# Performance work log

Measured on AMD Instinct MI355X. Metric: run time of the kernel, lower is better.

Reference implementation:

```python
import math
import jax
import jax.numpy as jnp
from jax import lax

D_MODEL = 1024
BATCH = 4
SEQ = 4096
DEPTH = 2

GRID_W = 64
CTX_LEN = 256
EPS = 1e-6
N_MOD = 6

MLA_HEADS = 4
Q_LORA = 256
KV_LORA = 128
QK_NOPE = 64
QK_ROPE = 32
V_HEAD = 64
MLA_WIDTH = MLA_HEADS * V_HEAD
MLA_SCALE = (QK_NOPE + QK_ROPE) ** -0.5
ROPE_THETA = 10000.0
Q_BLOCK = 128

SC_WIDTH = 256
SC_KERNEL = 3

SSD_HEADS = 8
SSD_HEAD_DIM = 64
SSD_WIDTH = SSD_HEADS * SSD_HEAD_DIM
SSD_GROUPS = 2
SSD_STATE = 64
SSD_CONV = 3
SSD_CHUNK = 128
SSD_GN = SSD_GROUPS * SSD_STATE
SSD_XBC = SSD_WIDTH + 2 * SSD_GN

D_MIX = MLA_WIDTH + SC_WIDTH + SSD_WIDTH
IN_MLA = Q_LORA + KV_LORA + QK_ROPE
IN_SC = 3 * SC_WIDTH
IN_SSD = SSD_WIDTH + SSD_XBC + 2 * SSD_HEADS
D_IN = IN_MLA + IN_SC + IN_SSD
D_FF = 4 * D_MODEL


def _rms_norm(x, g):
    xf = x.astype(jnp.float32)
    y = xf * lax.rsqrt(jnp.mean(xf * xf, axis=-1, keepdims=True) + EPS)
    return (y * g.astype(jnp.float32)).astype(x.dtype)


def _modulate(h, shift, scale):
    return h * (1 + scale) + shift


def _dwconv(x, w):
    k = w.shape[0]
    return lax.conv_general_dilated(
        x, w[:, None, :].astype(x.dtype), window_strides=(1,),
        padding=[(k // 2, k // 2)], dimension_numbers=('NWC', 'WIO', 'NWC'),
        feature_group_count=x.shape[-1])


def _axial_rope_tables(rows):
    half = QK_ROPE // 2
    inv_freq = ROPE_THETA ** (-jnp.arange(0, half, 2, dtype=jnp.float32) / half)
    row = jnp.repeat(jnp.arange(rows, dtype=jnp.float32), GRID_W)
    col = jnp.tile(jnp.arange(GRID_W, dtype=jnp.float32), rows)
    ang_r = row[:, None] * inv_freq
    ang_c = col[:, None] * inv_freq
    ang = jnp.concatenate([ang_r, ang_r, ang_c, ang_c], axis=-1)
    return jnp.cos(ang), jnp.sin(ang)


def _apply_rope(x, cos, sin):
    xf = x.astype(jnp.float32)
    a, b, c, d = jnp.split(xf, 4, axis=-1)
    rot = jnp.concatenate([-b, a, -d, c], axis=-1)
    return (xf * cos + rot * sin).astype(x.dtype)


def _split_in(u):
    return u[..., :IN_MLA], u[..., IN_MLA:IN_MLA + IN_SC], u[..., IN_MLA + IN_SC:]


def _mla_kv(u, kv_g, w_ukv, rope):
    b, l, _ = u.shape
    ckv = _rms_norm(u[..., Q_LORA:Q_LORA + KV_LORA], kv_g)
    kv = (ckv @ w_ukv).reshape(b, l, MLA_HEADS, QK_NOPE + V_HEAD)
    k_nope, v = kv[..., :QK_NOPE], kv[..., QK_NOPE:]
    k_rope = u[..., Q_LORA + KV_LORA:]
    if rope is not None:
        k_rope = _apply_rope(k_rope, rope[0], rope[1])
    k_rope = jnp.broadcast_to(k_rope[:, :, None, :], (b, l, MLA_HEADS, QK_ROPE))
    return jnp.concatenate([k_nope, k_rope], axis=-1), v


def _mla_q(u, q_g, w_uq, rope):
    b, l, _ = u.shape
    cq = _rms_norm(u[..., :Q_LORA], q_g)
    q = (cq @ w_uq).reshape(b, l, MLA_HEADS, QK_NOPE + QK_ROPE)
    if rope is not None:
        q_rope = _apply_rope(q[..., QK_NOPE:], rope[0][:, None, :], rope[1][:, None, :])
        q = jnp.concatenate([q[..., :QK_NOPE], q_rope], axis=-1)
    return q


def _softmax_attend(q, k, v):
    s = jnp.einsum('bqhd,bkhd->bhqk', q, k).astype(jnp.float32) * MLA_SCALE
    p = jax.nn.softmax(s, axis=-1).astype(v.dtype)
    return jnp.einsum('bhqk,bkhd->bqhd', p, v)


def _blocked_attention(q, k, v):
    b, l, h, d = q.shape
    nb = l // Q_BLOCK
    qb = q.reshape(b, nb, Q_BLOCK, h, d).transpose(1, 0, 2, 3, 4)
    o = lax.map(lambda qi: _softmax_attend(qi, k, v), qb)
    return o.transpose(1, 0, 2, 3, 4).reshape(b, l, h * V_HEAD)


def _short_conv(u, w):
    gate_b, gate_c, val = jnp.split(u, 3, axis=-1)
    return gate_b * _dwconv(gate_c * val, w)


def _segsum_exp(cs):
    t = cs.shape[-1]
    diff = cs[..., :, None] - cs[..., None, :]
    mask = jnp.tril(jnp.ones((t, t), dtype=bool))
    return jnp.exp(jnp.where(mask, diff, -jnp.inf))


def _ssd_chunked(xs, dt, a, bm, cm, h0):
    b, l, h, p = xs.shape
    nc = l // SSD_CHUNK
    rep = h // SSD_GROUPS
    f32 = jnp.float32
    xdt = (xs.astype(f32) * dt[..., None]).reshape(b, nc, SSD_CHUNK, h, p)
    bc = jnp.repeat(bm.astype(f32), rep, axis=2).reshape(b, nc, SSD_CHUNK, h, SSD_STATE)
    cc = jnp.repeat(cm.astype(f32), rep, axis=2).reshape(b, nc, SSD_CHUNK, h, SSD_STATE)
    la = (dt * a).reshape(b, nc, SSD_CHUNK, h).transpose(0, 3, 1, 2)
    cs = jnp.cumsum(la, axis=-1)
    scores = jnp.einsum('bclhn,bcshn->bhcls', cc, bc) * _segsum_exp(cs)
    y_diag = jnp.einsum('bhcls,bcshp->bclhp', scores, xdt)
    decay_states = jnp.exp(cs[..., -1:] - cs).transpose(0, 2, 3, 1)
    states = jnp.einsum('bclhn,bclhp->bchpn', bc, xdt * decay_states[..., None])
    states = jnp.concatenate([h0[:, None], states], axis=1)
    chunk_tot = jnp.pad(cs[..., -1], ((0, 0), (0, 0), (1, 0)))
    decay_chunk = _segsum_exp(jnp.cumsum(chunk_tot, axis=-1))
    new_states = jnp.einsum('bhzc,bchpn->bzhpn', decay_chunk, states)
    state_decay = jnp.exp(cs).transpose(0, 2, 3, 1)[..., None]
    y_off = jnp.einsum('bclhn,bchpn->bclhp', cc, new_states[:, :-1]) * state_decay
    y = (y_diag + y_off).reshape(b, l, h, p)
    return y, new_states[:, -1]


def _ssd_prepare(u, conv_w, conv_b, dt_bias):
    b, l, _ = u.shape
    z = u[..., :SSD_WIDTH]
    xbc = jax.nn.silu(_dwconv(u[..., SSD_WIDTH:SSD_WIDTH + SSD_XBC], conv_w) + conv_b)
    xs = xbc[..., :SSD_WIDTH].reshape(b, l, SSD_HEADS, SSD_HEAD_DIM)
    bm = xbc[..., SSD_WIDTH:SSD_WIDTH + SSD_GN].reshape(b, l, SSD_GROUPS, SSD_STATE)
    cm = xbc[..., SSD_WIDTH + SSD_GN:].reshape(b, l, SSD_GROUPS, SSD_STATE)
    dt_raw = u[..., SSD_WIDTH + SSD_XBC:].reshape(b, l, 2, SSD_HEADS).astype(jnp.float32)
    dt = jax.nn.softplus(dt_raw + dt_bias.astype(jnp.float32))
    return z, xs, bm, cm, dt


def _bidir_ssd(xs, bm, cm, dt, a, h0):
    flip = lambda t: jnp.flip(t, axis=1)
    xs2 = jnp.stack([xs, flip(xs)])
    bm2 = jnp.stack([bm, flip(bm)])
    cm2 = jnp.stack([cm, flip(cm)])
    dt2 = jnp.stack([dt[:, :, 0], flip(dt[:, :, 1])])
    y2, h_final = jax.vmap(_ssd_chunked)(xs2, dt2, a, bm2, cm2, h0)
    return y2[0] + flip(y2[1]), h_final


def _ssd_output(y, xs, z, d_skip, norm_g):
    b, l = z.shape[0], z.shape[1]
    y = (y + d_skip.astype(jnp.float32)[:, None] * xs.astype(jnp.float32)).reshape(b, l, SSD_WIDTH)
    g = (y * jax.nn.silu(z.astype(jnp.float32))).reshape(b, l, SSD_GROUPS, SSD_WIDTH // SSD_GROUPS)
    g = g * lax.rsqrt(jnp.mean(g * g, axis=-1, keepdims=True) + EPS)
    return (g.reshape(b, l, SSD_WIDTH) * norm_g.astype(jnp.float32)).astype(z.dtype)


def _ffn_sublayer(x, shift, scale, gate, p):
    h = _modulate(_rms_norm(x, p['g_pre_ffn']), shift, scale)
    f = jnp.square(jax.nn.relu(h @ p['w_ff1'])) @ p['w_ff2']
    return x + gate * _rms_norm(f, p['g_post_ffn'])


def _layer(x, xc, mod, mod_c, rope, need_ctx, p):
    sh1, sc1, g1, sh2, sc2, g2 = jnp.split(mod[:, None, :], N_MOD, axis=-1)
    csh1, csc1, cg1, csh2, csc2, cg2 = jnp.split(mod_c, N_MOD, axis=-1)
    bsz, lc = xc.shape[0], xc.shape[1]

    h = _modulate(_rms_norm(x, p['g_pre_mix']), sh1, sc1)
    hc = _modulate(_rms_norm(xc, p['g_pre_mix']), csh1, csc1)
    ua, us, um = _split_in(h @ p['w_in'])
    uca, ucs, ucm = _split_in(hc @ p['w_in'])

    k, v = _mla_kv(ua, p['mla_kv_norm'], p['w_ukv'], rope)
    kc, vc = _mla_kv(uca, p['mla_kv_norm'], p['w_ukv'], None)
    q = _mla_q(ua, p['mla_q_norm'], p['w_uq'], rope)
    y_att = _blocked_attention(q, jnp.concatenate([kc, k], axis=1), jnp.concatenate([vc, v], axis=1))

    y_sc = _short_conv(us, p['sc_conv_w'])

    a = -jnp.exp(p['ssd_a_log'].astype(jnp.float32))
    zc, xsc, bmc, cmc, dtc = _ssd_prepare(ucm, p['ssd_conv_w'], p['ssd_conv_b'], p['ssd_dt_bias'])
    z, xs, bm, cm, dt = _ssd_prepare(um, p['ssd_conv_w'], p['ssd_conv_b'], p['ssd_dt_bias'])
    h0 = jnp.zeros((2, bsz, SSD_HEADS, SSD_HEAD_DIM, SSD_STATE), jnp.float32)
    yc_scan, h_ctx = _bidir_ssd(xsc, bmc, cmc, dtc, a, h0)
    y_scan, _ = _bidir_ssd(xs, bm, cm, dt, a, h_ctx)
    y_ssd = _ssd_output(y_scan, xs, z, p['ssd_d'], p['ssd_norm'])

    y = jnp.concatenate([y_att, y_sc, y_ssd], axis=-1) @ p['w_out']
    x = x + g1 * _rms_norm(y, p['g_post_mix'])
    x = _ffn_sublayer(x, sh2, sc2, g2, p)

    if need_ctx:
        qc = _mla_q(uca, p['mla_q_norm'], p['w_uq'], None)
        yc_att = _softmax_attend(qc, kc, vc).reshape(bsz, lc, MLA_WIDTH)
        yc_sc = _short_conv(ucs, p['sc_conv_w'])
        yc_ssd = _ssd_output(yc_scan, xsc, zc, p['ssd_d'], p['ssd_norm'])
        yc = jnp.concatenate([yc_att, yc_sc, yc_ssd], axis=-1) @ p['w_out']
        xc = xc + cg1 * _rms_norm(yc, p['g_post_mix'])
        xc = _ffn_sublayer(xc, csh2, csc2, cg2, p)
    return x, xc


def setup_inputs(seed: int = 0) -> dict:
    key = jax.random.key(seed)
    k = jax.random.split(key, 25)
    f32 = jnp.float32
    L = DEPTH

    def nrm(i, shape, scale):
        return jax.random.normal(k[i], shape, f32) * scale

    def gain(i, shape):
        return 1.0 + 0.1 * jax.random.normal(k[i], shape, f32)

    dt0 = jnp.exp(jax.random.uniform(k[16], (L, 2, SSD_HEADS), f32, math.log(1e-3), math.log(1e-1)))
    return {
        'x': nrm(0, (BATCH, SEQ, D_MODEL), 1.0),
        'c': nrm(1, (BATCH, D_MODEL), 1.0),
        'ctx': nrm(2, (BATCH, CTX_LEN, D_MODEL), 1.0),
        'c_ctx': nrm(3, (D_MODEL,), 1.0),
        'w_mod': nrm(4, (L, D_MODEL, N_MOD * D_MODEL), 0.5 * D_MODEL ** -0.5),
        'b_mod': nrm(5, (L, N_MOD * D_MODEL), 0.02),
        'g_pre_mix': gain(6, (L, D_MODEL)),
        'w_in': nrm(7, (L, D_MODEL, D_IN), D_MODEL ** -0.5),
        'mla_q_norm': gain(8, (L, Q_LORA)),
        'w_uq': nrm(9, (L, Q_LORA, MLA_HEADS * (QK_NOPE + QK_ROPE)), Q_LORA ** -0.5),
        'mla_kv_norm': gain(10, (L, KV_LORA)),
        'w_ukv': nrm(11, (L, KV_LORA, MLA_HEADS * (QK_NOPE + V_HEAD)), KV_LORA ** -0.5),
        'sc_conv_w': nrm(12, (L, SC_KERNEL, SC_WIDTH), SC_KERNEL ** -0.5),
        'ssd_conv_w': nrm(13, (L, SSD_CONV, SSD_XBC), SSD_CONV ** -0.5),
        'ssd_conv_b': nrm(14, (L, SSD_XBC), 0.02),
        'ssd_a_log': jnp.log(jax.random.uniform(k[15], (L, 2, SSD_HEADS), f32, 1.0, 16.0)),
        'ssd_dt_bias': dt0 + jnp.log(-jnp.expm1(-dt0)),
        'ssd_d': gain(17, (L, SSD_HEADS)),
# ... rest of the reference not shown
```

## Files before the change

kernel.hip:

```cpp
#include <hip/hip_runtime.h>
#include <hip/hip_cooperative_groups.h>
#include <stdint.h>
#include <stdio.h>
namespace cg = cooperative_groups;

#ifndef MEGA
#define MEGA 1
#endif
#ifndef REP_GEMM
#define REP_GEMM 1
#endif
#ifndef REP_ATT
#define REP_ATT 1
#endif
#ifndef REP_SSD
#define REP_SSD 1
#endif

typedef unsigned short bf16_t;
using bf16x8 = __attribute__((ext_vector_type(8))) short;
using s16x4  = __attribute__((ext_vector_type(4))) short;
using f32x4  = __attribute__((ext_vector_type(4))) float;
using f32x16 = __attribute__((ext_vector_type(16))) float;
using u32x4  = __attribute__((ext_vector_type(4))) unsigned;
// ... 109 lines not shown
#pragma unroll
    for (int jj = 0; jj < 4; ++jj) o[jj] = pack2(tile[(kc * 8 + 2 * jj) * 65 + nn], tile[(kc * 8 + 2 * jj + 1) * 65 + nn]);
    *(u32x4*)(wt + (size_t)(n0 + nn) * K + k0 + kc * 8) = o;
  }
  __syncthreads();
}

DI void modgemv_item(const Params& p, int layer, int ct, char* smem) {
  float* s = (float*)smem;
  float* red = s + 5 * 1024;
  const int tid = ltid(), w = tid >> 6, lane = tid & 63;
  for (int i = tid; i < 5 * 1024; i += 256) {
    int bb = i >> 10, k = i & 1023;
    float v = bb < 4 ? p.c[bb * 1024 + k] : p.c_ctx[k];
    s[i] = silu_f(v);
  }
  __syncthreads();
  const float* wm = p.w_mod + (size_t)layer * 1024 * 6144;
  const int n = ct * 64 + lane;
  float acc[5] = {0.f, 0.f, 0.f, 0.f, 0.f};
#pragma unroll 16
  for (int k = w * 256; k < w * 256 + 256; ++k) {
    float wv = wm[(size_t)k * 6144 + n];
#pragma unroll
    for (int bb = 0; bb < 5; ++bb) acc[bb] += s[bb * 1024 + k] * wv;
  }
#pragma unroll
  for (int bb = 0; bb < 5; ++bb) red[(w * 5 + bb) * 64 + lane] = acc[bb];
  __syncthreads();
  for (int i = tid; i < 320; i += 256) {
    int bb = i >> 6, ln = i & 63;
    float v = red[(0 * 5 + bb) * 64 + ln] + red[(1 * 5 + bb) * 64 + ln] + red[(2 * 5 + bb) * 64 + ln] + red[(3 * 5 + bb) * 64 + ln];
    int nn = ct * 64 + ln;
    v += p.b_mod[layer * 6144 + nn];
    ((float*)(p.ws + OFF_MOD))[(size_t)(layer * 5 + bb) * 6144 + nn] = v;
  }
  __syncthreads();
}

DI void phase_prep0(const Params& p, int bid, int nb, char* smem) {
  constexpr int PER = 2984;
  for (int it = bid; it < 192 + 2 * PER; it += nb) {
    if (it < 192) { modgemv_item(p, it / 96, it % 96, smem); continue; }
    int layer = (it - 192) / PER, j = (it - 192) % PER;
    if (j < 640) transpose_item(p.w_in + (size_t)layer * 1024 * DIN, nullptr, 0, wt_ptr(p, layer, WT_IN), 1024, DIN, j / 40, j % 40, smem);
    else if ((j -= 640) < 24) transpose_item(p.w_uq + (size_t)layer * 256 * 384, p.q_norm + layer * 256, 0, wt_ptr(p, layer, WT_UQ), 256, 384, j / 6, j % 6, smem);
    else if ((j -= 24) < 16) transpose_item(p.w_ukv + (size_t)layer * 128 * 512, p.kv_norm + layer * 128, 0, wt_ptr(p, layer, WT_UKV), 128, 512, j / 8, j % 8, smem);
    else if ((j -= 16) < 256) transpose_item(p.w_out + (size_t)layer * 1024 * 1024, p.ssd_norm + layer * 512, 512, wt_ptr(p, layer, WT_OUT), 1024, 1024, j / 16, j % 16, smem);
    else if ((j -= 256) < 1024) transpose_item(p.w_ff1 + (size_t)layer * 1024 * 4096, nullptr, 0, wt_ptr(p, layer, WT_FF1), 1024, 4096, j / 64, j % 64, smem);
    else { j -= 1024; transpose_item(p.w_ff2 + (size_t)layer * 4096 * 1024, nullptr, 0, wt_ptr(p, layer, WT_FF2), 4096, 1024, j / 16, j % 16, smem); }
  }
}

DI void write_h_row(const float4 xv[4], float rstd, const float* g, const float* sh, const float* sc, bf16_t* hrow, int lane) {
#pragma unroll
  for (int i = 0; i < 4; ++i) {
    int col = lane * 4 + 256 * i;
    float4 gg = *(const float4*)(g + col), s1 = *(const float4*)(sc + col), s0 = *(const float4*)(sh + col);
    float a = xv[i].x * rstd * gg.x * (1.f + s1.x) + s0.x;
    float b = xv[i].y * rstd * gg.y * (1.f + s1.y) + s0.y;
    float c = xv[i].z * rstd * gg.z * (1.f + s1.z) + s0.z;
    float d = xv[i].w * rstd * gg.w * (1.f + s1.w) + s0.w;
    u32x2 o; o[0] = pack2(a, b); o[1] = pack2(c, d);
    *(u32x2*)(hrow + col) = o;
  }
}
DI float ssq4(const float4 v[4]) {
  float s = 0.f;
#pragma unroll
  for (int i = 0; i < 4; ++i) s += v[i].x * v[i].x + v[i].y * v[i].y + v[i].z * v[i].z + v[i].w * v[i].w;
  return s;
}
DI void load_bf_row(const bf16_t* r, int lane, float4 v[4]) {
#pragma unroll
  for (int i = 0; i < 4; ++i) {
    u32x2 t = *(const u32x2*)(r + lane * 4 + 256 * i);
    v[i] = make_float4(lo2f(t[0]), hi2f(t[0]), lo2f(t[1]), hi2f(t[1]));
  }
}

DI void phase_h0(const Params& p, int bid, int nb) {
  const int w = ltid() >> 6, lane = ltid() & 63;
  bf16_t* H = (bf16_t*)(p.ws + OFF_H);
  for (int row = bid * 4 + w; row < MT; row += nb * 4) {
    const float* xr = xin_row(p, 0, row);
    float4 xv[4];
#pragma unroll
    for (int i = 0; i < 4; ++i) xv[i] = *(const float4*)(xr + lane * 4 + 256 * i);
    float rstd = rsqrtf(wave_sum(ssq4(xv)) * (1.f / DM) + EPS);
    write_h_row(xv, rstd, p.g_pre_mix, mod_ptr(p, 0, row, 0), mod_ptr(p, 0, row, 1), H + (size_t)row * DM, lane);
  }
}

DI void phase_postmix(const Params& p, int layer, int bid, int nb) {
  const int w = ltid() >> 6, lane = ltid() & 63;
  const int M = layer == 0 ? MT : ML;
  bf16_t* H = (bf16_t*)(p.ws + OFF_H);
  const bf16_t* Y = (const bf16_t*)(p.ws + OFF_U);
  for (int row = bid * 4 + w; row < M; row += nb * 4) {
    float4 yv[4], xv[4];
    load_bf_row(Y + (size_t)row * DM, lane, yv);
    const float* xr = xin_row(p, layer, row);
#pragma unroll
    for (int i = 0; i < 4; ++i) xv[i] = *(const float4*)(xr + lane * 4 + 256 * i);
    float rstd = rsqrtf(wave_sum(ssq4(yv)) * (1.f / DM) + EPS);
    const float* g1 = mod_ptr(p, layer, row, 2);
    const float* gp = p.g_post_mix + layer * DM;
    float* xo = xst_row(p, row);
#pragma unroll
    for (int i = 0; i < 4; ++i) {
      int col = lane * 4 + 256 * i;
      float4 a = *(const float4*)(g1 + col), b = *(const float4*)(gp + col);
      xv[i].x += a.x * yv[i].x * rstd * b.x; xv[i].y += a.y * yv[i].y * rstd * b.y;
      xv[i].z += a.z * yv[i].z * rstd * b.z; xv[i].w += a.w * yv[i].w * rstd * b.w;
      *(float4*)(xo + col) = xv[i];
    }
    float rstd1 = rsqrtf(wave_sum(ssq4(xv)) * (1.f / DM) + EPS);
    write_h_row(xv, rstd1, p.g_pre_ffn + layer * DM, mod_ptr(p, layer, row, 3), mod_ptr(p, layer, row, 4), H + (size_t)row * DM, lane);
  }
}

DI void phase_postffn(const Params& p, int layer, int bid, int nb) {
  const int w = ltid() >> 6, lane = ltid() & 63;
  const int M = layer == 0 ? MT : ML;
  bf16_t* H = (bf16_t*)(p.ws + OFF_H);
  for (int row = bid * 4 + w; row < M; row += nb * 4) {
    float4 fv[4], xv[4];
    if (row < ML) load_bf_row(H + (size_t)row * DM, lane, fv);
    else {
      const float* pp = (const float*)(p.ws + OFF_END2) + (size_t)(row - ML) * DM;
#pragma unroll
      for (int i = 0; i < 4; ++i) {
        float4 a = *(const float4*)(pp + lane * 4 + 256 * i), b = *(const float4*)(pp + (size_t)MC * DM + lane * 4 + 256 * i);
        float4 c = *(const float4*)(pp + (size_t)2 * MC * DM + lane * 4 + 256 * i), d = *(const float4*)(pp + (size_t)3 * MC * DM + lane * 4 + 256 * i);
        fv[i] = make_float4((a.x + b.x) + (c.x + d.x), (a.y + b.y) + (c.y + d.y), (a.z + b.z) + (c.z + d.z), (a.w + b.w) + (c.w + d.w));
      }
    }
    float* xo = xst_row(p, row);
#pragma unroll
    for (int i = 0; i < 4; ++i) xv[i] = *(const float4*)(xo + lane * 4 + 256 * i);
    float rstd = rsqrtf(wave_sum(ssq4(fv)) * (1.f / DM) + EPS);
    const float* g2 = mod_ptr(p, layer, row, 5);
    const float* gp = p.g_post_ffn + layer * DM;
#pragma unroll
    for (int i = 0; i < 4; ++i) {
      int col = lane * 4 + 256 * i;
      float4 a = *(const float4*)(g2 + col), b = *(const float4*)(gp + col);
      xv[i].x += a.x * fv[i].x * rstd * b.x; xv[i].y += a.y * fv[i].y * rstd * b.y;
      xv[i].z += a.z * fv[i].z * rstd * b.z; xv[i].w += a.w * fv[i].w * rstd * b.w;
      *(float4*)(xo + col) = xv[i];
    }
    if (layer == 0) {
      float rstd1 = rsqrtf(wave_sum(ssq4(xv)) * (1.f / DM) + EPS);
      write_h_row(xv, rstd1, p.g_pre_mix + DM, mod_ptr(p, 1, row, 0), mod_ptr(p, 1, row, 1), H + (size_t)row * DM, lane);
    }
  }
}

DI void phase_prep(const Params& p, int layer, int bid, int nb) {
  const int w = ltid() >> 6, lane = ltid() & 63;
  const bf16_t* U = (const bf16_t*)(p.ws + OFF_U);
  float* DT = (float*)(p.ws + OFF_DT);
  float* RS = (float*)(p.ws + OFF_RSTD);
  bf16_t* KB = (bf16_t*)(p.ws + OFF_KB);
  bf16_t* XBC = (bf16_t*)(p.ws + OFF_XBC);
  bf16_t* YM = (bf16_t*)(p.ws + OFF_H);
  const float* scw = p.sc_w + layer * 3 * 256;
  const float* cw = p.ssd_cw + layer * 3 * 768;
  const float* cb = p.ssd_cb + layer * 768;
  const int c4 = lane * 4;
  const float4 sw0 = *(const float4*)(scw + c4), sw1 = *(const float4*)(scw + 256 + c4), sw2 = *(const float4*)(scw + 512 + c4);
  float4 cwk[3][3], cbi[3];
#pragma unroll
  for (int i = 0; i < 3; ++i) {
    cbi[i] = *(const float4*)(cb + c4 + 256 * i);
#pragma unroll
    for (int k = 0; k < 3; ++k) cwk[i][k] = *(const float4*)(cw + k * 768 + c4 + 256 * i);
  }
  const float dtb = p.dt_bias[layer * 16 + (lane & 15)];
  const float invf = exp2f(-(float)(2 * (lane & 7)) * (13.287712379549449f / 16.f));
  for (int row = bid * 4 + w; row < MT; row += nb * 4) {
    int b, t, L, pos;
    const bool lat = row < ML;
    if (lat) { b = row >> 12; t = row & 4095; L = SEQ; pos = t + CTX; }
    else { int rr = row - ML; b = rr >> 8; t = rr & 255; L = CTX; pos = t; }
    const bf16_t* u0 = U + (size_t)row * DIN;
    const bool hp = t > 0, hn = t < L - 1;
    const bf16_t* um = hp ? u0 - DIN : u0;
    const bf16_t* up = hn ? u0 + DIN : u0;
    const float mp = hp ? 1.f : 0.f, mn = hn ? 1.f : 0.f;
    const u32x2 vq = *(const u32x2*)(u0 + c4);
    const u32x2 vkv = *(const u32x2*)(u0 + U_CKV + (lane & 31) * 4);
    const float kr = bf2f(u0[U_KR + (lane & 31)]);
    const u32x2 gcm = *(const u32x2*)(um + U_GC + c4), gc0 = *(const u32x2*)(u0 + U_GC + c4), gcp = *(const u32x2*)(up + U_GC + c4);
    const u32x2 vvm = *(const u32x2*)(um + U_VAL + c4), vv0 = *(const u32x2*)(u0 + U_VAL + c4), vvp = *(const u32x2*)(up + U_VAL + c4);
    const u32x2 gb = *(const u32x2*)(u0 + U_GB + c4);
    u32x2 xm[3], x0[3], xp[3];
#pragma unroll
    for (int i = 0; i < 3; ++i) {
      xm[i] = *(const u32x2*)(um + U_XBC + c4 + 256 * i);
      x0[i] = *(const u32x2*)(u0 + U_XBC + c4 + 256 * i);
      xp[i] = *(const u32x2*)(up + U_XBC + c4 + 256 * i);
    }
    const float dtr = DT[(size_t)row * 16 + (lane & 15)];
    {
      float a = lo2f(vq[0]), bq = hi2f(vq[0]), c = lo2f(vq[1]), d = hi2f(vq[1]);
      float ss = wave_sum(a * a + bq * bq + c * c + d * d);
// ... 90 lines not shown
  gload(0);
  float gs[4][2];
  if (GN) {
#pragma unroll
    for (int i = 0; i < 4; ++i) {
      const float4 s0 = *(const float4*)(ssq + (size_t)(row0 + sr + 32 * i) * 8), s1 = *(const float4*)(ssq + (size_t)(row0 + sr + 32 * i) * 8 + 4);
      gs[i][0] = rsqrtf((s0.x + s0.y + s0.z + s0.w) * (1.f / 256) + EPS);
      gs[i][1] = rsqrtf((s1.x + s1.y + s1.z + s1.w) * (1.f / 256) + EPS);
    }
  }
  auto swrite = [&](int kt) {
    if (GN && kt >= 8) {
      const int g = (kt - 8) >> 2;
#pragma unroll
      for (int i = 0; i < 4; ++i) {
        const float sc = g ? gs[i][1] : gs[i][0];
#pragma unroll
        for (int jj = 0; jj < 4; ++jj) ra[i][jj] = pack2(lo2f(ra[i][jj]) * sc, hi2f(ra[i][jj]) * sc);
      }
    }
    bf16_t* As = S0 + (kt & 1) * GBUF;
    bf16_t* Bs = As + 128 * GST;
#pragma unroll
    for (int i = 0; i < 4; ++i) {
      *(u32x4*)(As + (sr + 32 * i) * GST + sp * 8) = ra[i];
      *(u32x4*)(Bs + (sr + 32 * i) * GST + sp * 8) = rb[i];
    }
  };
  const int KT = K / 64;
  swrite(0);
  if (KT > 1) gload(64);
  __syncthreads();
  for (int kt = 0; kt < KT; ++kt) {
    const bf16_t* As = S0 + (kt & 1) * GBUF;
    const bf16_t* Bs = As + 128 * GST;
#pragma unroll
    for (int ks = 0; ks < 2; ++ks) {
      bf16x8 af[4], bfr[4];
#pragma unroll
      for (int m = 0; m < 4; ++m) af[m] = *(const bf16x8*)(As + (wr * 64 + m * 16 + fr) * GST + ks * 32 + fq * 8);
#pragma unroll
      for (int n = 0; n < 4; ++n) bfr[n] = *(const bf16x8*)(Bs + (wc * 64 + n * 16 + fr) * GST + ks * 32 + fq * 8);
#pragma unroll
      for (int m = 0; m < 4; ++m)
#pragma unroll
        for (int n = 0; n < 4; ++n) acc[m][n] = MFMA16(bfr[n], af[m], acc[m][n]);
      if (ks == 0 && kt + 1 < KT) {
        swrite(kt + 1);
        if (kt + 2 < KT) gload((kt + 2) * 64);
      }
    }
    __syncthreads();
  }
#pragma unroll
  for (int m = 0; m < 4; ++m)
#pragma unroll
    for (int n = 0; n < 4; ++n) epi(row0 + wr * 64 + m * 16 + fr, col0 + wc * 64 + n * 16 + fq * 4, acc[m][n]);
}

template <class Epi>
DI void gemm_tile_glds(const bf16_t* __restrict__ A, int lda, const bf16_t* __restrict__ Bt, int ldb, int K, int row0, int col0, char* smem, Epi epi) {
  const int tid = ltid(), wid = tid >> 6, lane = tid & 63, wr = wid >> 1, wc = wid & 1, fr = lane & 15, fq = lane >> 4;
  f32x4 acc[4][4];
#pragma unroll
  for (int m = 0; m < 4; ++m)
#pragma unroll
    for (int n = 0; n < 4; ++n) acc[m][n] = f32x4{0.f, 0.f, 0.f, 0.f};
  const int crow = tid >> 3, cslot = tid & 7, cpart = cslot ^ (crow & 7);
  const bf16_t* ga = A + (size_t)(row0 + crow) * lda + cpart * 8;
  const bf16_t* gb = Bt + (size_t)(col0 + crow) * ldb + cpart * 8;
  auto issue = [&](int kt, int stage) {
    char* sa = smem + stage * 32768 + tid * 16;
#pragma unroll
    for (int i = 0; i < 4; ++i) {
      __builtin_amdgcn_global_load_lds((const unsigned*)(ga + (size_t)(32 * i) * lda + kt * 64), (__attribute__((address_space(3))) unsigned*)(sa + i * 4096), 16, 0, 0);
      __builtin_amdgcn_global_load_lds((const unsigned*)(gb + (size_t)(32 * i) * ldb + kt * 64), (__attribute__((address_space(3))) unsigned*)(sa + 16384 + i * 4096), 16, 0, 0);
    }
  };
  const int KT = K / 64;
  issue(0, 0);
  asm volatile("s_waitcnt vmcnt(0)" ::: "memory");
  __syncthreads();
  const int sw = fr & 7;
  for (int kt = 0; kt < KT; ++kt) {
    if (kt + 1 < KT) issue(kt + 1, (kt + 1) & 1);
    const char* As = smem + (kt & 1) * 32768;
    const char* Bs = As + 16384;
#pragma unroll
    for (int ks = 0; ks < 2; ++ks) {
      bf16x8 af[4], bfr[4];
      const int so = ((ks * 4 + fq) ^ sw) * 16;
#pragma unroll
      for (int m = 0; m < 4; ++m) af[m] = *(const bf16x8*)(As + (wr * 64 + m * 16 + fr) * 128 + so);
#pragma unroll
      for (int n = 0; n < 4; ++n) bfr[n] = *(const bf16x8*)(Bs + (wc * 64 + n * 16 + fr) * 128 + so);
#pragma unroll
      for (int m = 0; m < 4; ++m)
#pragma unroll
        for (int n = 0; n < 4; ++n) acc[m][n] = MFMA16(bfr[n], af[m], acc[m][n]);
    }
    asm volatile("s_waitcnt vmcnt(0)" ::: "memory");
    __syncthreads();
  }
#pragma unroll
  for (int m = 0; m < 4; ++m)
#pragma unroll
    for (int n = 0; n < 4; ++n) epi(row0 + wr * 64 + m * 16 + fr, col0 + wc * 64 + n * 16 + fq * 4, acc[m][n]);
}

constexpr int G8_HT = 128 * 64;
// ... 21 lines not shown
    dst[n][k] = *reinterpret_cast<const bf16x8*>((char*)G8_SB(b, h) + g8_lds_byte(wc * 32 + n * 16 + fr, k * 32 + fq * 8))
#define G8_MMA(ai, bj, At, Bx) do { __builtin_amdgcn_s_setprio(1); \
    _Pragma("unroll") for (int m = 0; m < 4; ++m) _Pragma("unroll") for (int n = 0; n < 2; ++n) _Pragma("unroll") for (int k = 0; k < 2; ++k) \
      acc[ai][bj][m][n] = __builtin_amdgcn_mfma_f32_16x16x32_bf16(Bx[n][k], At[m][k], acc[ai][bj][m][n], 0, 0, 0); \
    __builtin_amdgcn_s_setprio(0); } while (0)
#define G8_WAIT_V(n) asm volatile("s_waitcnt vmcnt(" #n ")" ::: "memory")
#define G8_WAIT_L(n) asm volatile("s_waitcnt lgkmcnt(" #n ")" ::: "memory")
#define G8_BAR __builtin_amdgcn_s_barrier()
#define G8_SCHED __builtin_amdgcn_sched_barrier(0)
  const int wid = tid >> 6, lane = tid & 63, wr = wid >> 2, wc = wid & 3, fr = lane & 15, fq = lane >> 4;
  f32x4 acc[2][2][4][2];
#pragma unroll
  for (int a = 0; a < 2; ++a)
#pragma unroll
    for (int b = 0; b < 2; ++b)
#pragma unroll
      for (int m = 0; m < 4; ++m)
#pragma unroll
        for (int n = 0; n < 2; ++n) acc[a][b][m][n] = f32x4{0.f, 0.f, 0.f, 0.f};
  bf16x8 At[4][2], B0[2][2], B1[2][2];
  const int nt = K / 64;
  G8_STAGE(G8_SB(0, 0), Bt, ldb, bcol, 0); G8_STAGE(G8_SA(0, 0), A, lda, brow, 0);
  G8_STAGE(G8_SB(0, 1), Bt, ldb, bcol + 128, 0); G8_STAGE(G8_SA(0, 1), A, lda, brow + 128, 0);
  if (wr == 1) G8_BAR;
  G8_WAIT_V(4); G8_BAR;
  G8_STAGE(G8_SB(1, 0), Bt, ldb, bcol, 1); G8_STAGE(G8_SA(1, 0), A, lda, brow, 1); G8_STAGE(G8_SB(1, 1), Bt, ldb, bcol + 128, 1);
  G8_WAIT_V(6); G8_BAR;
  for (int t = 0; t < nt - 2; t += 2) {
    G8_LDB(B0, 0, 0); G8_SCHED; G8_LDA(At, 0, 0); G8_STAGE(G8_SA(1, 1), A, lda, brow + 128, t + 1);
    G8_WAIT_L(8); G8_BAR; G8_WAIT_L(0); G8_MMA(0, 0, At, B0); G8_BAR; G8_SCHED;
    G8_LDB(B1, 0, 1); G8_STAGE(G8_SB(0, 0), Bt, ldb, bcol, t + 2);
    G8_BAR; G8_WAIT_L(0); G8_MMA(0, 1, At, B1); G8_BAR;
    G8_LDA(At, 0, 1); G8_STAGE(G8_SA(0, 0), A, lda, brow, t + 2);
    G8_BAR; G8_WAIT_L(0); G8_MMA(1, 0, At, B0); G8_BAR; G8_SCHED;
    G8_STAGE(G8_SB(0, 1), Bt, ldb, bcol + 128, t + 2);
    G8_WAIT_V(6); G8_BAR; G8_MMA(1, 1, At, B1); G8_BAR;
    G8_LDB(B0, 1, 0); G8_SCHED; G8_LDA(At, 1, 0); G8_STAGE(G8_SA(0, 1), A, lda, brow + 128, t + 2);
    G8_WAIT_L(8); G8_BAR; G8_WAIT_L(0); G8_MMA(0, 0, At, B0); G8_BAR; G8_SCHED;
    G8_LDB(B1, 1, 1); G8_STAGE(G8_SB(1, 0), Bt, ldb, bcol, t + 3);
    G8_BAR; G8_WAIT_L(0); G8_MMA(0, 1, At, B1); G8_BAR;
    G8_LDA(At, 1, 1); G8_STAGE(G8_SA(1, 0), A, lda, brow, t + 3);
    G8_BAR; G8_WAIT_L(0); G8_MMA(1, 0, At, B0); G8_BAR; G8_SCHED;
    G8_STAGE(G8_SB(1, 1), Bt, ldb, bcol + 128, t + 3);
    G8_WAIT_V(6); G8_BAR; G8_MMA(1, 1, At, B1); G8_BAR;
  }
  { G8_LDB(B0, 0, 0); G8_LDA(At, 0, 0); G8_STAGE(G8_SA(1, 1), A, lda, brow + 128, nt - 1);
    G8_BAR; G8_WAIT_L(0); G8_MMA(0, 0, At, B0); G8_BAR;
    G8_LDB(B1, 0, 1); G8_BAR; G8_WAIT_L(0); G8_MMA(0, 1, At, B1); G8_BAR;
    G8_LDA(At, 0, 1); G8_WAIT_V(4); G8_BAR; G8_WAIT_L(0); G8_MMA(1, 0, At, B0); G8_MMA(1, 1, At, B1); G8_BAR; }
  { G8_LDB(B0, 1, 0); G8_LDA(At, 1, 0); G8_WAIT_V(2); G8_BAR; G8_WAIT_L(0); G8_MMA(0, 0, At, B0); G8_BAR;
    G8_LDB(B1, 1, 1); G8_WAIT_V(0); G8_BAR; G8_WAIT_L(0); G8_MMA(0, 1, At, B1); G8_BAR;
    G8_LDA(At, 1, 1); G8_BAR; G8_WAIT_L(0); G8_MMA(1, 0, At, B0); G8_MMA(1, 1, At, B1); G8_BAR; }
  if (wr == 0) G8_BAR;
#pragma unroll
  for (int ai = 0; ai < 2; ++ai)
#pragma unroll
    for (int bj = 0; bj < 2; ++bj)
#pragma unroll
      for (int m = 0; m < 4; ++m)
#pragma unroll
        for (int n = 0; n < 2; ++n) epi(brow + ai * 128 + wr * 64 + m * 16 + fr, bcol + bj * 128 + wc * 32 + n * 16 + fq * 4, acc[ai][bj][m][n]);
  __syncthreads();
}

struct EpiBF {
  bf16_t* out; int ldo;
  DI void operator()(int row, int col, const f32x4& a) const {
    u32x2 o; o[0] = pack2(a[0], a[1]); o[1] = pack2(a[2], a[3]);
    *(u32x2*)(out + (size_t)row * ldo + col) = o;
  }
};
struct EpiRelu2 {
  bf16_t* out; int ldo;
  DI void operator()(int row, int col, const f32x4& a) const {
    float r0 = fmaxf(a[0], 0.f), r1 = fmaxf(a[1], 0.f), r2 = fmaxf(a[2], 0.f), r3 = fmaxf(a[3], 0.f);
    u32x2 o; o[0] = pack2(r0 * r0, r1 * r1); o[1] = pack2(r2 * r2, r3 * r3);
    *(u32x2*)(out + (size_t)row * ldo + col) = o;
  }
};
struct EpiU {
  bf16_t* u; float* dt;
  DI void operator()(int row, int col, const f32x4& a) const {
    if (col < DIN) {
      u32x2 o; o[0] = pack2(a[0], a[1]); o[1] = pack2(a[2], a[3]);
      *(u32x2*)(u + (size_t)row * DIN + col) = o;
      if (col >= U_DT) *(float4*)(dt + (size_t)row * 16 + col - U_DT) = make_float4(a[0], a[1], a[2], a[3]);
    }
  }
};
struct EpiQ {
  bf16_t* q; const float* rs;
  DI void operator()(int row, int col, const f32x4& a) const {
    const float r = rs[row * 2];
    u32x2 o; o[0] = pack2(a[0] * r, a[1] * r); o[1] = pack2(a[2] * r, a[3] * r);
    *(u32x2*)(q + (size_t)row * 384 + col) = o;
  }
};
struct EpiKV {
  bf16_t* kb; bf16_t* vt; const float* rs;
  DI void operator()(int row, int col, const f32x4& a) const {
    int b, pos;
    if (row < ML) { b = row >> 12; pos = (row & 4095) + CTX; } else { int rr = row - ML; b = rr >> 8; pos = rr & 255; }
    const int head = col >> 7, d = col & 127;
    const float r = rs[row * 2 + 1];
    if (d < 64) {
      u32x2 o; o[0] = pack2(a[0] * r, a[1] * r); o[1] = pack2(a[2] * r, a[3] * r);
      *(u32x2*)(kb + ((size_t)(b * 4 + head) * LK + pos) * 96 + d) = o;
    } else {
#pragma unroll
      for (int j = 0; j < 4; ++j) vt[((size_t)(b * 4 + head) * 64 + (d - 64 + j)) * LK + pos] = f2bf(a[j] * r);
    }
  }
};

struct EpiPart {
  float* part;
  DI void operator()(int row, int col, const f32x4& a) const {
    *(float4*)(part + (size_t)(row - ML) * DM + col) = make_float4(a[0], a[1], a[2], a[3]);
  }
};
DI void phase_inproj(const Params& p, int layer, int bid, int nb, char* smem) {
  EpiU epi{(bf16_t*)(p.ws + OFF_U), (float*)(p.ws + OFF_DT)};
  const int x = bid & 7, per = nb >> 3;
  for (int rep = 0; rep < REP_GEMM; ++rep)
  for (int q = bid >> 3; q < 85; q += per) {
    const int m = (x >> 1) * 17 + q / 5, n = 5 * (x & 1) + q % 5;
    gemm8_tile((const bf16_t*)(p.ws + OFF_H), DM, wt_ptr(p, layer, WT_IN), 1024, 1024, m * 256, n * 256, smem, epi);
  }
}
DI void phase_wout(const Params& p, int layer, int lid, int nvb, char* smem) {
  const int M = layer == 0 ? MT : ML;
  EpiBF epi{(bf16_t*)(p.ws + OFF_U), DM};
  const int x = lid & 7, per = nvb >> 3;
  for (int rep = 0; rep < REP_GEMM; ++rep)
  for (int q = lid >> 3; q < M / 128; q += per)
    gemm_tile<true>((const bf16_t*)(p.ws + OFF_H), DM, wt_ptr(p, layer, WT_OUT), 1024, ((q >> 3) * 8 + x) * 128, (q & 7) * 128, smem, epi, (const float*)(p.ws + OFF_SSQ));
}
DI void phase_ff1(const Params& p, int layer, int bid, int nb, int vbid, int nvb, char* smem, char* smem_half) {
  EpiRelu2 epi{(bf16_t*)(p.ws + OFF_F1), DFF};
  const int x = bid & 7, per = nb >> 3;
  for (int rep = 0; rep < REP_GEMM; ++rep) {
    for (int q = bid >> 3; q < 128; q += per) {
      const int m = (x >> 2) * 32 + (q >> 2), n = 4 * (x & 3) + (q & 3);
      gemm8_tile((const bf16_t*)(p.ws + OFF_H), DM, wt_ptr(p, layer, WT_FF1), 1024, 1024, m * 256, n * 256, smem, epi);
    }
    if (layer == 0)
      for (int it = vbid; it < (MC / 128) * 32; it += nvb)
        gemm_tile_glds((const bf16_t*)(p.ws + OFF_H), DM, wt_ptr(p, layer, WT_FF1), 1024, 1024, ML + (it / 32) * 128, (it % 32) * 128, smem_half, epi);
  }
}
DI void phase_ff2(const Params& p, int layer, int bid, int nb, int vbid, int nvb, char* smem, char* smem_half) {
  EpiBF epi{(bf16_t*)(p.ws + OFF_H), DM};
  const int x = bid & 7, per = nb >> 3;
  for (int rep = 0; rep < REP_GEMM; ++rep) {
    for (int q = bid >> 3; q < 32; q += per) {
      const int T = x * 32 + q;
      gemm8_tile((const bf16_t*)(p.ws + OFF_F1), DFF, wt_ptr(p, layer, WT_FF2), 4096, 4096, (T >> 2) * 256, (T & 3) * 256, smem, epi);
// ... 143 lines not shown
    f32x16 gacc;
#pragma unroll
    for (int i = 0; i < 16; ++i) gacc[i] = 0.f;
#pragma unroll
    for (int ks = 0; ks < 4; ++ks) {
      bf16x8 af = *(const bf16x8*)(Bs + (32 * st + r) * BST + 16 * ks + 8 * hh);
      gacc = MFMA32(af, cf[ks], gacc);
    }
#pragma unroll
    for (int i = 0; i < 16; ++i) {
      int s = 32 * st + crow(i, hh);
      float f;
      if (s < l) f = __expf(csf_l - csf[s]) * dtF[s];
      else if (s > l) f = __expf(csb_l - csb[s]) * dtB[s];
      else f = dtF[s] + dtB[s];
      gacc[i] *= f;
    }
#pragma unroll
    for (int s2 = 0; s2 < 2; ++s2) {
      bf16x8 mf = pack8(gacc, s2);
      int sb = 32 * st + 16 * s2 + 4 * hh;
#pragma unroll
      for (int pt = 0; pt < 2; ++pt) {
        u32x2 lo = *(const u32x2*)(XT + (32 * pt + r) * TST + sb);
        u32x2 hi = *(const u32x2*)(XT + (32 * pt + r) * TST + sb + 8);
        u32x4 xa; xa[0] = lo[0]; xa[1] = lo[1]; xa[2] = hi[0]; xa[3] = hi[1];
        yacc[pt] = MFMA32(__builtin_bit_cast(bf16x8, xa), mf, yacc[pt]);
      }
    }
  }
#pragma unroll
  for (int d = 0; d < 2; ++d) {
    const bf16_t* Hs = (const bf16_t*)(p.ws + OFF_SST) + ((((size_t)d * NB + b) * NCH + tc) * 8 + h) * 4096;
    const float e = __expf(d == 0 ? csf_l : csb_l);
#pragma unroll
    for (int pt = 0; pt < 2; ++pt) {
      f32x16 t;
#pragma unroll
      for (int i = 0; i < 16; ++i) t[i] = 0.f;
#pragma unroll
      for (int ks = 0; ks < 4; ++ks) {
        bf16x8 af = *(const bf16x8*)(Hs + (32 * pt + r) * 64 + 16 * ks + 8 * hh);
        t = MFMA32(af, cf[ks], t);
      }
#pragma unroll
      for (int i = 0; i < 16; ++i) yacc[pt][i] += e * t[i];
    }
  }
  const int row = row0 + l;
  const float Dh = p.ssd_d[layer * 8 + h];
  const bf16_t* U = (const bf16_t*)(p.ws + OFF_U);
  bf16_t* YM = (bf16_t*)(p.ws + OFF_H);
  float ssq = 0.f;
#pragma unroll
  for (int pt = 0; pt < 2; ++pt)
#pragma unroll
    for (int q = 0; q < 4; ++q) {
      int pp = 32 * pt + 8 * q + 4 * hh;
      u32x2 xv = *(const u32x2*)(XBC + (size_t)row * 768 + h * 64 + pp);
      u32x2 zv = *(const u32x2*)(U + (size_t)row * DIN + U_Z + h * 64 + pp);
      float y0 = (yacc[pt][4 * q + 0] + Dh * lo2f(xv[0])) * silu_f(lo2f(zv[0]));
      float y1 = (yacc[pt][4 * q + 1] + Dh * hi2f(xv[0])) * silu_f(hi2f(zv[0]));
      float y2 = (yacc[pt][4 * q + 2] + Dh * lo2f(xv[1])) * silu_f(lo2f(zv[1]));
      float y3 = (yacc[pt][4 * q + 3] + Dh * hi2f(xv[1])) * silu_f(hi2f(zv[1]));
      u32x2 o; o[0] = pack2(y0, y1); o[1] = pack2(y2, y3);
      float r0 = lo2f(o[0]), r1 = hi2f(o[0]), r2 = lo2f(o[1]), r3 = hi2f(o[1]);
      ssq += r0 * r0 + r1 * r1 + r2 * r2 + r3 * r3;
      *(u32x2*)(YM + (size_t)row * DM + 512 + h * 64 + pp) = o;
    }
  ssq += __shfl_xor(ssq, 32);
  if (hh == 0) ((float*)(p.ws + OFF_SSQ))[(size_t)row * 8 + h] = ssq;
  __syncthreads();
}

constexpr int KST = 104;
constexpr int VST = 68;
DI void attn_item(const Params& p, int b, int head, int qrow0, int t0, bool lat, int nkeys, char* smem) {
  bf16_t* Ks = (bf16_t*)smem;
  bf16_t* Vs = Ks + 64 * KST;
  const int tid = ltid(), w = tid >> 6, lane = tid & 63, r = lane & 31, hh = lane >> 5;
  const bf16_t* QB = (const bf16_t*)(p.ws + OFF_QB);
  const bf16_t* KB = (const bf16_t*)(p.ws + OFF_KB) + (size_t)(b * 4 + head) * LK * 96;
  const bf16_t* VT = (const bf16_t*)(p.ws + OFF_VT) + (size_t)(b * 4 + head) * 64 * LK;
  const float qscale = 0.10206207261596575f * 1.4426950408889634f;
  const int qrow = qrow0 + w * 32 + r;
  const int t = t0 + w * 32 + r;
  bf16x8 qf[6];
  {
    const bf16_t* src = QB + (size_t)qrow * 384 + head * 96;
#pragma unroll
    for (int s = 0; s < 4; ++s) {
      u32x4 v = *(const u32x4*)(src + 16 * s + 8 * hh);
      u32x4 o;
#pragma unroll
      for (int j = 0; j < 4; ++j) o[j] = pack2(lo2f(v[j]) * qscale, hi2f(v[j]) * qscale);
      qf[s] = __builtin_bit_cast(bf16x8, o);
    }
#pragma unroll
    for (int s = 4; s < 6; ++s) {
      u32x4 va = *(const u32x4*)(src + 16 * s), vb = *(const u32x4*)(src + 16 * s + 8);
      float posf = s == 4 ? (float)(t >> 6) : (float)(t & 63);
      float o[8];
#pragma unroll
      for (int j = 0; j < 8; ++j) {
        float a = (j & 1) ? hi2f(va[j >> 1]) : lo2f(va[j >> 1]);
        float bb = (j & 1) ? hi2f(vb[j >> 1]) : lo2f(vb[j >> 1]);
        float res;
        if (lat) {
          float invf = exp2f(-(float)(2 * j) * (13.287712379549449f / 16.f));
          float rev = posf * invf * 0.15915494309189535f;
          float cs = __builtin_amdgcn_cosf(rev), sn = __builtin_amdgcn_sinf(rev);
          res = hh == 0 ? a * cs - bb * sn : bb * cs + a * sn;
        } else res = hh == 0 ? a : bb;
// ... 379 lines not shown
```

Baseline: 1.752 ms.

## Hoist epilogue loads and widen GEMM output stores via lane shuffles

The row-wise norm and modulation phases now load every gain and modulation vector up front, before the wave reductions, so their global-load latency overlaps the reduction. The 256-tile GEMM epilogue exchanges half-packed bf16 fragments between lanes with a shuffle so each lane issues one 16-byte store instead of two 8-byte stores. Per-row rstd scales in the Q/KV epilogues are loaded once per row, not per fragment, and the SSD output loads are batched ahead of their math. This trades more live registers, and possible occupancy pressure, for fewer and wider memory transactions.

```diff
diff --git a/kernel.hip b/kernel.hip
--- a/kernel.hip
+++ b/kernel.hip
@@ -185,15 +185,22 @@
   }
 }
 
-DI void write_h_row(const float4 xv[4], float rstd, const float* g, const float* sh, const float* sc, bf16_t* hrow, int lane) {
+struct HMod { float4 g[4], s1[4], s0[4]; };
+DI void load_hmod(HMod& m, const float* g, const float* sh, const float* sc, int lane) {
 #pragma unroll
   for (int i = 0; i < 4; ++i) {
-    int col = lane * 4 + 256 * i;
-    float4 gg = *(const float4*)(g + col), s1 = *(const float4*)(sc + col), s0 = *(const float4*)(sh + col);
-    float a = xv[i].x * rstd * gg.x * (1.f + s1.x) + s0.x;
-    float b = xv[i].y * rstd * gg.y * (1.f + s1.y) + s0.y;
-    float c = xv[i].z * rstd * gg.z * (1.f + s1.z) + s0.z;
-    float d = xv[i].w * rstd * gg.w * (1.f + s1.w) + s0.w;
+    const int col = lane * 4 + 256 * i;
+    m.g[i] = *(const float4*)(g + col); m.s1[i] = *(const float4*)(sc + col); m.s0[i] = *(const float4*)(sh + col);
+  }
+}
+DI void write_h_row(const float4 xv[4], float rstd, const HMod& m, bf16_t* hrow, int lane) {
+#pragma unroll
+  for (int i = 0; i < 4; ++i) {
+    const int col = lane * 4 + 256 * i;
+    float a = xv[i].x * rstd * m.g[i].x * (1.f + m.s1[i].x) + m.s0[i].x;
+    float b = xv[i].y * rstd * m.g[i].y * (1.f + m.s1[i].y) + m.s0[i].y;
+    float c = xv[i].z * rstd * m.g[i].z * (1.f + m.s1[i].z) + m.s0[i].z;
+    float d = xv[i].w * rstd * m.g[i].w * (1.f + m.s1[i].w) + m.s0[i].w;
     u32x2 o; o[0] = pack2(a, b); o[1] = pack2(c, d);
     *(u32x2*)(hrow + col) = o;
   }
@@ -220,8 +227,9 @@
     float4 xv[4];
 #pragma unroll
     for (int i = 0; i < 4; ++i) xv[i] = *(const float4*)(xr + lane * 4 + 256 * i);
+    HMod m; load_hmod(m, p.g_pre_mix, mod_ptr(p, 0, row, 0), mod_ptr(p, 0, row, 1), lane);
     float rstd = rsqrtf(wave_sum(ssq4(xv)) * (1.f / DM) + EPS);
-    write_h_row(xv, rstd, p.g_pre_mix, mod_ptr(p, 0, row, 0), mod_ptr(p, 0, row, 1), H + (size_t)row * DM, lane);
+    write_h_row(xv, rstd, m, H + (size_t)row * DM, lane);
   }
 }
 
@@ -231,25 +239,28 @@
   bf16_t* H = (bf16_t*)(p.ws + OFF_H);
   const bf16_t* Y = (const bf16_t*)(p.ws + OFF_U);
   for (int row = bid * 4 + w; row < M; row += nb * 4) {
-    float4 yv[4], xv[4];
+    float4 yv[4], xv[4], ga[4], gb[4];
     load_bf_row(Y + (size_t)row * DM, lane, yv);
     const float* xr = xin_row(p, layer, row);
-#pragma unroll
-    for (int i = 0; i < 4; ++i) xv[i] = *(const float4*)(xr + lane * 4 + 256 * i);
-    float rstd = rsqrtf(wave_sum(ssq4(yv)) * (1.f / DM) + EPS);
     const float* g1 = mod_ptr(p, layer, row, 2);
     const float* gp = p.g_post_mix + layer * DM;
+#pragma unroll
+    for (int i = 0; i < 4; ++i) {
+      const int col = lane * 4 + 256 * i;
+      xv[i] = *(const float4*)(xr + col); ga[i] = *(const float4*)(g1 + col); gb[i] = *(const float4*)(gp + col);
+    }
+    HMod m; load_hmod(m, p.g_pre_ffn + layer * DM, mod_ptr(p, layer, row, 3), mod_ptr(p, layer, row, 4), lane);
+    float rstd = rsqrtf(wave_sum(ssq4(yv)) * (1.f / DM) + EPS);
     float* xo = xst_row(p, row);
 #pragma unroll
     for (int i = 0; i < 4; ++i) {
-      int col = lane * 4 + 256 * i;
-      float4 a = *(const float4*)(g1 + col), b = *(const float4*)(gp + col);
-      xv[i].x += a.x * yv[i].x * rstd * b.x; xv[i].y += a.y * yv[i].y * rstd * b.y;
-      xv[i].z += a.z * yv[i].z * rstd * b.z; xv[i].w += a.w * yv[i].w * rstd * b.w;
-      *(float4*)(xo + col) = xv[i];
-    }
+      xv[i].x += ga[i].x * yv[i].x * rstd * gb[i].x; xv[i].y += ga[i].y * yv[i].y * rstd * gb[i].y;
+      xv[i].z += ga[i].z * yv[i].z * rstd * gb[i].z; xv[i].w += ga[i].w * yv[i].w * rstd * gb[i].w;
+    }
+#pragma unroll
+    for (int i = 0; i < 4; ++i) *(float4*)(xo + lane * 4 + 256 * i) = xv[i];
     float rstd1 = rsqrtf(wave_sum(ssq4(xv)) * (1.f / DM) + EPS);
-    write_h_row(xv, rstd1, p.g_pre_ffn + layer * DM, mod_ptr(p, layer, row, 3), mod_ptr(p, layer, row, 4), H + (size_t)row * DM, lane);
+    write_h_row(xv, rstd1, m, H + (size_t)row * DM, lane);
   }
 }
 
@@ -270,22 +281,27 @@
       }
     }
     float* xo = xst_row(p, row);
-#pragma unroll
-    for (int i = 0; i < 4; ++i) xv[i] = *(const float4*)(xo + lane * 4 + 256 * i);
-    float rstd = rsqrtf(wave_sum(ssq4(fv)) * (1.f / DM) + EPS);
     const float* g2 = mod_ptr(p, layer, row, 5);
     const float* gp = p.g_post_ffn + layer * DM;
+    float4 ga[4], gb[4];
 #pragma unroll
     for (int i = 0; i < 4; ++i) {
-      int col = lane * 4 + 256 * i;
-      float4 a = *(const float4*)(g2 + col), b = *(const float4*)(gp + col);
-      xv[i].x += a.x * fv[i].x * rstd * b.x; xv[i].y += a.y * fv[i].y * rstd * b.y;
-      xv[i].z += a.z * fv[i].z * rstd * b.z; xv[i].w += a.w * fv[i].w * rstd * b.w;
-      *(float4*)(xo + col) = xv[i];
-    }
+      const int col = lane * 4 + 256 * i;
+      xv[i] = *(const float4*)(xo + col); ga[i] = *(const float4*)(g2 + col); gb[i] = *(const float4*)(gp + col);
+    }
+    HMod m;
+    if (layer == 0) load_hmod(m, p.g_pre_mix + DM, mod_ptr(p, 1, row, 0), mod_ptr(p, 1, row, 1), lane);
+    float rstd = rsqrtf(wave_sum(ssq4(fv)) * (1.f / DM) + EPS);
+#pragma unroll
+    for (int i = 0; i < 4; ++i) {
+      xv[i].x += ga[i].x * fv[i].x * rstd * gb[i].x; xv[i].y += ga[i].y * fv[i].y * rstd * gb[i].y;
+      xv[i].z += ga[i].z * fv[i].z * rstd * gb[i].z; xv[i].w += ga[i].w * fv[i].w * rstd * gb[i].w;
+    }
+#pragma unroll
+    for (int i = 0; i < 4; ++i) *(float4*)(xo + lane * 4 + 256 * i) = xv[i];
     if (layer == 0) {
       float rstd1 = rsqrtf(wave_sum(ssq4(xv)) * (1.f / DM) + EPS);
-      write_h_row(xv, rstd1, p.g_pre_mix + DM, mod_ptr(p, 1, row, 0), mod_ptr(p, 1, row, 1), H + (size_t)row * DM, lane);
+      write_h_row(xv, rstd1, m, H + (size_t)row * DM, lane);
     }
   }
 }
@@ -482,10 +498,13 @@
     }
     __syncthreads();
   }
+  float rsc[4];
+#pragma unroll
+  for (int m = 0; m < 4; ++m) rsc[m] = epi.scale(row0 + wr * 64 + m * 16 + fr);
 #pragma unroll
   for (int m = 0; m < 4; ++m)
 #pragma unroll
-    for (int n = 0; n < 4; ++n) epi(row0 + wr * 64 + m * 16 + fr, col0 + wc * 64 + n * 16 + fq * 4, acc[m][n]);
+    for (int n = 0; n < 4; ++n) epi(row0 + wr * 64 + m * 16 + fr, col0 + wc * 64 + n * 16 + fq * 4, acc[m][n], rsc[m]);
 }
 
 template <class Epi>
@@ -613,19 +632,34 @@
     G8_LDB(B1, 1, 1); G8_WAIT_V(0); G8_BAR; G8_WAIT_L(0); G8_MMA(0, 1, At, B1); G8_BAR;
     G8_LDA(At, 1, 1); G8_BAR; G8_WAIT_L(0); G8_MMA(1, 0, At, B0); G8_MMA(1, 1, At, B1); G8_BAR; }
   if (wr == 0) G8_BAR;
+  const bool odd = fq & 1;
 #pragma unroll
   for (int ai = 0; ai < 2; ++ai)
 #pragma unroll
     for (int bj = 0; bj < 2; ++bj)
 #pragma unroll
-      for (int m = 0; m < 4; ++m)
-#pragma unroll
-        for (int n = 0; n < 2; ++n) epi(brow + ai * 128 + wr * 64 + m * 16 + fr, bcol + bj * 128 + wc * 32 + n * 16 + fq * 4, acc[ai][bj][m][n]);
+      for (int m = 0; m < 4; ++m) {
+        const int row = brow + ai * 128 + wr * 64 + m * 16 + fr, cb = bcol + bj * 128 + wc * 32;
+        epi.side(row, cb + fq * 4, acc[ai][bj][m][0]);
+        epi.side(row, cb + 16 + fq * 4, acc[ai][bj][m][1]);
+        const u32x2 p0 = epi.pack(acc[ai][bj][m][0]), p1 = epi.pack(acc[ai][bj][m][1]);
+        const u32x2 snd = odd ? p0 : p1;
+        u32x2 rcv; rcv[0] = (unsigned)__shfl_xor((int)snd[0], 16); rcv[1] = (unsigned)__shfl_xor((int)snd[1], 16);
+        u32x4 o;
+        if (odd) { o[0] = rcv[0]; o[1] = rcv[1]; o[2] = p1[0]; o[3] = p1[1]; }
+        else     { o[0] = p0[0]; o[1] = p0[1]; o[2] = rcv[0]; o[3] = rcv[1]; }
+        epi.store16(row, odd ? cb + 16 + (fq - 1) * 4 : cb + fq * 4, o);
+      }
   __syncthreads();
 }
 
 struct EpiBF {
   bf16_t* out; int ldo;
+  DI void side(int, int, const f32x4&) const {}
+  DI u32x2 pack(const f32x4& a) const { u32x2 o; o[0] = pack2(a[0], a[1]); o[1] = pack2(a[2], a[3]); return o; }
+  DI void store16(int row, int col, const u32x4& v) const { *(u32x4*)(out + (size_t)row * ldo + col) = v; }
+  DI float scale(int) const { return 1.f; }
+  DI void operator()(int row, int col, const f32x4& a, float) const { (*this)(row, col, a); }
   DI void operator()(int row, int col, const f32x4& a) const {
     u32x2 o; o[0] = pack2(a[0], a[1]); o[1] = pack2(a[2], a[3]);
     *(u32x2*)(out + (size_t)row * ldo + col) = o;
@@ -633,6 +667,12 @@
 };
 struct EpiRelu2 {
   bf16_t* out; int ldo;
+  DI void side(int, int, const f32x4&) const {}
+  DI u32x2 pack(const f32x4& a) const {
+    float r0 = fmaxf(a[0], 0.f), r1 = fmaxf(a[1], 0.f), r2 = fmaxf(a[2], 0.f), r3 = fmaxf(a[3], 0.f);
+    u32x2 o; o[0] = pack2(r0 * r0, r1 * r1); o[1] = pack2(r2 * r2, r3 * r3); return o;
+  }
+  DI void store16(int row, int col, const u32x4& v) const { *(u32x4*)(out + (size_t)row * ldo + col) = v; }
   DI void operator()(int row, int col, const f32x4& a) const {
     float r0 = fmaxf(a[0], 0.f), r1 = fmaxf(a[1], 0.f), r2 = fmaxf(a[2], 0.f), r3 = fmaxf(a[3], 0.f);
     u32x2 o; o[0] = pack2(r0 * r0, r1 * r1); o[1] = pack2(r2 * r2, r3 * r3);
@@ -641,6 +681,9 @@
 };
 struct EpiU {
   bf16_t* u; float* dt;
+  DI void side(int row, int col, const f32x4& a) const { if (col >= U_DT && col < DIN) *(float4*)(dt + (size_t)row * 16 + col - U_DT) = make_float4(a[0], a[1], a[2], a[3]); }
+  DI u32x2 pack(const f32x4& a) const { u32x2 o; o[0] = pack2(a[0], a[1]); o[1] = pack2(a[2], a[3]); return o; }
+  DI void store16(int row, int col, const u32x4& v) const { if (col < DIN) *(u32x4*)(u + (size_t)row * DIN + col) = v; }
   DI void operator()(int row, int col, const f32x4& a) const {
     if (col < DIN) {
       u32x2 o; o[0] = pack2(a[0], a[1]); o[1] = pack2(a[2], a[3]);
@@ -651,19 +694,19 @@
 };
 struct EpiQ {
   bf16_t* q; const float* rs;
-  DI void operator()(int row, int col, const f32x4& a) const {
-    const float r = rs[row * 2];
+  DI float scale(int row) const { return rs[row * 2]; }
+  DI void operator()(int row, int col, const f32x4& a, float r) const {
     u32x2 o; o[0] = pack2(a[0] * r, a[1] * r); o[1] = pack2(a[2] * r, a[3] * r);
     *(u32x2*)(q + (size_t)row * 384 + col) = o;
   }
 };
 struct EpiKV {
   bf16_t* kb; bf16_t* vt; const float* rs;
-  DI void operator()(int row, int col, const f32x4& a) const {
+  DI float scale(int row) const { return rs[row * 2 + 1]; }
+  DI void operator()(int row, int col, const f32x4& a, float r) const {
     int b, pos;
     if (row < ML) { b = row >> 12; pos = (row & 4095) + CTX; } else { int rr = row - ML; b = rr >> 8; pos = rr & 255; }
     const int head = col >> 7, d = col & 127;
-    const float r = rs[row * 2 + 1];
     if (d < 64) {
       u32x2 o; o[0] = pack2(a[0] * r, a[1] * r); o[1] = pack2(a[2] * r, a[3] * r);
       *(u32x2*)(kb + ((size_t)(b * 4 + head) * LK + pos) * 96 + d) = o;
@@ -913,13 +956,21 @@
   const bf16_t* U = (const bf16_t*)(p.ws + OFF_U);
   bf16_t* YM = (bf16_t*)(p.ws + OFF_H);
   float ssq = 0.f;
+  u32x2 xvv[2][4], zvv[2][4];
 #pragma unroll
   for (int pt = 0; pt < 2; ++pt)
 #pragma unroll
     for (int q = 0; q < 4; ++q) {
-      int pp = 32 * pt + 8 * q + 4 * hh;
-      u32x2 xv = *(const u32x2*)(XBC + (size_t)row * 768 + h * 64 + pp);
-      u32x2 zv = *(const u32x2*)(U + (size_t)row * DIN + U_Z + h * 64 + pp);
+      const int pp = 32 * pt + 8 * q + 4 * hh;
+      xvv[pt][q] = *(const u32x2*)(XBC + (size_t)row * 768 + h * 64 + pp);
+      zvv[pt][q] = *(const u32x2*)(U + (size_t)row * DIN + U_Z + h * 64 + pp);
+    }
+#pragma unroll
+  for (int pt = 0; pt < 2; ++pt)
+#pragma unroll
+    for (int q = 0; q < 4; ++q) {
+      const int pp = 32 * pt + 8 * q + 4 * hh;
+      const u32x2 xv = xvv[pt][q], zv = zvv[pt][q];
       float y0 = (yacc[pt][4 * q + 0] + Dh * lo2f(xv[0])) * silu_f(lo2f(zv[0]));
       float y1 = (yacc[pt][4 * q + 1] + Dh * hi2f(xv[0])) * silu_f(hi2f(zv[0]));
       float y2 = (yacc[pt][4 * q + 2] + Dh * lo2f(xv[1])) * silu_f(lo2f(zv[1]));
```

Measured after the change: 1.709 ms. 2.4% less time.
